# Kernel tuning notes

Hardware: AMD Instinct MI355X
Metric: run time of the kernel (lower is better)

## Reference

```python
import jax, jax.numpy as jnp
from jax import lax

D_MODEL = 1024
BATCH = 2
SEQ = 8192
DEPTH = 2
DEC_BATCH = 32
DEC_SEQ = 32

A_HEADS = 8
A_HEAD_DIM = 64
DA = A_HEADS * A_HEAD_DIM
W_LORA = 64
A_LORA = 64
V_LORA = 32
G_LORA = 160
RWKV_COLS = 3 * DA + W_LORA + A_LORA + G_LORA
B_HEADS = 4
B_KEY_DIM = 128
B_VAL_DIM = 128
BK = B_HEADS * B_KEY_DIM
DB = B_HEADS * B_VAL_DIM
HGRN_COLS = 2 * BK + 2 * DB
GATE_COLS = 2 * D_MODEL
P_TOTAL = RWKV_COLS + HGRN_COLS + GATE_COLS
D_FF = 4 * D_MODEL
HGRN_BLOCK = 16
RMS_EPS = 1e-6
GN_EPS = 64e-5


def rmsnorm(x, w):
    xf = x.astype(jnp.float32)
    y = xf * lax.rsqrt(jnp.mean(xf * xf, axis=-1, keepdims=True) + RMS_EPS)
    return (y * w.astype(jnp.float32)).astype(x.dtype)


def rwkv7_recurrence(r, w, k, v, a, b, s0):
    f32 = jnp.float32
    xs = tuple(jnp.moveaxis(t.astype(f32), 1, 0) for t in (r, w, k, v, a, b))

    def step(s, inp):
        r_t, w_t, k_t, v_t, a_t, b_t = inp
        sa = jnp.einsum('bhvk,bhk->bhv', s, a_t)
        s = s * w_t[:, :, None, :] + sa[..., None] * b_t[:, :, None, :] + v_t[..., None] * k_t[:, :, None, :]
        return s, jnp.einsum('bhvk,bhk->bhv', s, r_t)

    s, ys = lax.scan(step, s0.astype(f32), xs)
    return jnp.moveaxis(ys, 0, 1), s


def hgrn2_chunked(q, k, v, logf, s0):
    f32 = jnp.float32
    bsz, t_len, n_h, _ = q.shape
    v_dim = v.shape[-1]
    pad = (-t_len) % HGRN_BLOCK

    def prep(t):
        t = jnp.pad(t.astype(f32), ((0, 0), (0, pad), (0, 0), (0, 0)))
        t = t.reshape(bsz, -1, HGRN_BLOCK, n_h, t.shape[-1])
        return jnp.transpose(t, (1, 0, 3, 2, 4))

    mask = jnp.tril(jnp.ones((HGRN_BLOCK, HGRN_BLOCK), dtype=bool))[:, :, None]

    def step(s, inp):
        qc, kc, vc, gc = inp
        g_cum = jnp.cumsum(gc, axis=2)
        diff = g_cum[:, :, :, None, :] - g_cum[:, :, None, :, :]
        decay = jnp.exp(jnp.where(mask, diff, -jnp.inf))
        att = jnp.einsum('bhtk,bhtsk,bhsk->bhts', qc, decay, kc)
        o = jnp.einsum('bhtk,bhkv->bhtv', qc * jnp.exp(g_cum), s) + jnp.einsum('bhts,bhsv->bhtv', att, vc)
        g_last = g_cum[:, :, -1:, :]
        s = jnp.exp(g_last[:, :, 0, :])[..., None] * s + jnp.einsum('bhsk,bhsv->bhkv', kc * jnp.exp(g_last - g_cum), vc)
        return s, o

    s, o = lax.scan(step, s0.astype(f32), (prep(q), prep(k), prep(v), prep(logf)))
    o = jnp.transpose(o, (1, 0, 3, 2, 4)).reshape(bsz, -1, n_h, v_dim)[:, :t_len]
    return o, s


def token_mixer(h, l, lb, shift_prev, s_rwkv, s_hgrn, v_first, p):
    f32 = jnp.float32
    bsz, t_len, _ = h.shape
    proj = h @ p['w_in'][l]
    rw = proj[..., :RWKV_COLS]
    hg = proj[..., RWKV_COLS:RWKV_COLS + HGRN_COLS]
    gates = jax.nn.sigmoid(proj[..., RWKV_COLS + HGRN_COLS:])

    prev = jnp.concatenate([shift_prev[:, None, :].astype(rw.dtype), rw[:, :-1]], axis=1)
    rw_mix = rw + (prev - rw) * p['rwkv_mu'][l]
    r, k, v, wl, al, gl = jnp.split(rw_mix, [DA, 2 * DA, 3 * DA, 3 * DA + W_LORA, 3 * DA + W_LORA + A_LORA], axis=-1)
    w_raw = (p['rwkv_w0'][l] + jnp.tanh(wl) @ p['rwkv_w2'][l]).astype(f32)
    decay = jnp.exp(-jnp.exp(-jax.nn.softplus(-w_raw) - 0.5))
    a = jax.nn.sigmoid((p['rwkv_a0'][l] + al @ p['rwkv_a2'][l]).astype(f32))
    g = jax.nn.sigmoid(gl) @ p['rwkv_g2'][l]
    if l == 0:
        v_first = v
    else:
        vg = jax.nn.sigmoid(p['rwkv_v0'][l - 1] + (v @ p['rwkv_vres_w1'][l - 1]) @ p['rwkv_vres_w2'][l - 1])
        v = v + (v_first - v) * vg

    def heads(t):
        return t.reshape(bsz, t_len, A_HEADS, A_HEAD_DIM).astype(f32)

    r_h, v_h, a_h, w_h = heads(r), heads(v), heads(a), heads(decay)
    kk = heads(k * p['rwkv_k_k'][l])
    kk = kk * lax.rsqrt(jnp.maximum(jnp.sum(kk * kk, axis=-1, keepdims=True), 1e-24))
    k_a = p['rwkv_k_a'][l].astype(f32).reshape(A_HEADS, A_HEAD_DIM)
    k_h = heads(k) * (1.0 + (a_h - 1.0) * k_a)
    y, s_rwkv_new = rwkv7_recurrence(r_h, w_h, k_h, v_h, -kk, kk * a_h, s_rwkv)
    g_mean = jnp.mean(y, axis=-1, keepdims=True)
    g_var = jnp.mean(jnp.square(y - g_mean), axis=-1, keepdims=True)
    y = (y - g_mean) * lax.rsqrt(g_var + GN_EPS) * p['rwkv_ln_w'][l].astype(f32).reshape(A_HEADS, A_HEAD_DIM) \
        + p['rwkv_ln_b'][l].astype(f32).reshape(A_HEADS, A_HEAD_DIM)
    y = y + jnp.sum(r_h * k_h * p['rwkv_r_k'][l].astype(f32), axis=-1, keepdims=True) * v_h
    y_a = (y.reshape(bsz, t_len, DA).astype(h.dtype) * g) @ p['w_out_a'][l]

    q, fz, i_in, og = jnp.split(hg, [BK, 2 * BK, 2 * BK + DB], axis=-1)
    f = lb + (1.0 - lb) * jax.nn.sigmoid(fz.astype(f32))

    def bheads(t, d):
        return t.reshape(bsz, t_len, B_HEADS, d)

    o, s_hgrn_new = hgrn2_chunked(bheads(jax.nn.silu(q), B_KEY_DIM), bheads(1.0 - f, B_KEY_DIM),
                                  bheads(i_in, B_VAL_DIM), bheads(jnp.log(f), B_KEY_DIM), s_hgrn)
    o = o * lax.rsqrt(jnp.mean(o * o, axis=-1, keepdims=True) + RMS_EPS)
    o = o.reshape(bsz, t_len, DB).astype(h.dtype) * p['hgrn_norm_w'][l] * jax.nn.silu(og)
    y_b = o @ p['w_out_b'][l]

    mix = (gates[..., :D_MODEL] * y_a + gates[..., D_MODEL:] * y_b) @ p['w_out'][l]
    return mix, v_first, rw[:, -1], s_rwkv_new.astype(h.dtype), s_hgrn_new.astype(h.dtype)


def trunk(x, state_shift, state_rwkv, state_hgrn, p):
    lb_soft = jax.nn.softmax(p['hgrn_lb_logits'].astype(jnp.float32), axis=0)
    lb_all = jnp.cumsum(lb_soft, axis=0) - lb_soft[0]
    v_first = None
    shifts, rwkv_states, hgrn_states = [], [], []
    for l in range(DEPTH):
        h = rmsnorm(x, p['norm_mix'][l])
        mix, v_first, sh, sa, sb = token_mixer(h, l, lb_all[l], state_shift[l], state_rwkv[l], state_hgrn[l], v_first, p)
        x = x + mix
        h = rmsnorm(x, p['norm_ffn'][l])
        x = x + jnp.square(jax.nn.relu(h @ p['w_ffn_up'][l])) @ p['w_ffn_down'][l]
        shifts.append(sh)
        rwkv_states.append(sa)
        hgrn_states.append(sb)
    y = rmsnorm(x, p['norm_final'])
    return y, jnp.stack(shifts), jnp.stack(rwkv_states), jnp.stack(hgrn_states)


def setup_inputs(seed: int = 0) -> dict:
    key = jax.random.key(seed)
    ks = iter(jax.random.split(key, 40))
    f32 = jnp.float32

    def nrm(shape, scale):
        return jax.random.normal(next(ks), shape, f32) * scale

    def gain(shape):
        return 1.0 + nrm(shape, 0.02)

    return {
        'x_prompt': nrm((BATCH, SEQ, D_MODEL), 1.0),
        'x_sample': nrm((DEC_BATCH, DEC_SEQ, D_MODEL), 1.0),
        'state_shift': nrm((DEPTH, DEC_BATCH, RWKV_COLS), 1.0),
        'state_rwkv': nrm((DEPTH, DEC_BATCH, A_HEADS, A_HEAD_DIM, A_HEAD_DIM), 0.2),
        'state_hgrn': nrm((DEPTH, DEC_BATCH, B_HEADS, B_KEY_DIM, B_VAL_DIM), 0.5),
        'norm_mix': gain((DEPTH, D_MODEL)),
        'w_in': nrm((DEPTH, D_MODEL, P_TOTAL), D_MODEL ** -0.5),
        'rwkv_mu': jax.random.uniform(next(ks), (DEPTH, RWKV_COLS), f32, 0.2, 0.8),
        'rwkv_w0': jax.random.uniform(next(ks), (DEPTH, DA), f32, -6.0, 1.0),
        'rwkv_w2': nrm((DEPTH, W_LORA, DA), 0.1 * W_LORA ** -0.5),
        'rwkv_a0': nrm((DEPTH, DA), 0.1),
        'rwkv_a2': nrm((DEPTH, A_LORA, DA), 0.1 * A_LORA ** -0.5),
        'rwkv_g2': nrm((DEPTH, G_LORA, DA), G_LORA ** -0.5),
        'rwkv_v0': 1.0 + nrm((DEPTH - 1, DA), 0.1),
        'rwkv_vres_w1': nrm((DEPTH - 1, DA, V_LORA), DA ** -0.5),
        'rwkv_vres_w2': nrm((DEPTH - 1, V_LORA, DA), 0.1 * V_LORA ** -0.5),
        'rwkv_k_k': 0.85 + nrm((DEPTH, DA), 0.02),
        'rwkv_k_a': gain((DEPTH, DA)),
        'rwkv_r_k': nrm((DEPTH, A_HEADS, A_HEAD_DIM), 0.1),
        'rwkv_ln_w': gain((DEPTH, DA)),
        'rwkv_ln_b': nrm((DEPTH, DA), 0.02),
        'hgrn_lb_logits': nrm((DEPTH, BK), 0.1),
        'hgrn_norm_w': gain((DEPTH, DB)),
        'w_out_a': nrm((DEPTH, DA, D_MODEL), DA ** -0.5),
        'w_out_b': nrm((DEPTH, DB, D_MODEL), DB ** -0.5),
        'w_out': nrm((DEPTH, D_MODEL, D_MODEL), D_MODEL ** -0.5),
        'norm_ffn': gain((DEPTH, D_MODEL)),
        'w_ffn_up': nrm((DEPTH, D_MODEL, D_FF), D_MODEL ** -0.5),
        'w_ffn_down': nrm((DEPTH, D_FF, D_MODEL), D_FF ** -0.5),
        'norm_final': gain((D_MODEL,)),
    }


def reference(x_prompt, x_sample, state_shift, state_rwkv, state_hgrn, norm_mix, w_in, rwkv_mu, rwkv_w0, rwkv_w2,
              rwkv_a0, rwkv_a2, rwkv_g2, rwkv_v0, rwkv_vres_w1, rwkv_vres_w2, rwkv_k_k, rwkv_k_a, rwkv_r_k,
              rwkv_ln_w, rwkv_ln_b, hgrn_lb_logits, hgrn_norm_w, w_out_a, w_out_b, w_out, norm_ffn, w_ffn_up,
              w_ffn_down, norm_final):
    p = dict(norm_mix=norm_mix, w_in=w_in, rwkv_mu=rwkv_mu, rwkv_w0=rwkv_w0, rwkv_w2=rwkv_w2, rwkv_a0=rwkv_a0,
             rwkv_a2=rwkv_a2, rwkv_g2=rwkv_g2, rwkv_v0=rwkv_v0, rwkv_vres_w1=rwkv_vres_w1,
             rwkv_vres_w2=rwkv_vres_w2, rwkv_k_k=rwkv_k_k, rwkv_k_a=rwkv_k_a, rwkv_r_k=rwkv_r_k,
             rwkv_ln_w=rwkv_ln_w, rwkv_ln_b=rwkv_ln_b, hgrn_lb_logits=hgrn_lb_logits, hgrn_norm_w=hgrn_norm_w,
             w_out_a=w_out_a, w_out_b=w_out_b, w_out=w_out, norm_ffn=norm_ffn, w_ffn_up=w_ffn_up,
             w_ffn_down=w_ffn_down, norm_final=norm_final)
    dt = x_prompt.dtype
    bp = x_prompt.shape[0]
    zero_shift = jnp.zeros((DEPTH, bp, RWKV_COLS), dt)
    zero_rwkv = jnp.zeros((DEPTH, bp, A_HEADS, A_HEAD_DIM, A_HEAD_DIM), dt)
    zero_hgrn = jnp.zeros((DEPTH, bp, B_HEADS, B_KEY_DIM, B_VAL_DIM), dt)
    y_prompt, shift_p, rwkv_p, hgrn_p = trunk(x_prompt, zero_shift, zero_rwkv, zero_hgrn, p)
    y_sample, shift_s, rwkv_s, hgrn_s = trunk(x_sample, state_shift, state_rwkv, state_hgrn, p)
    return (y_prompt, y_sample, shift_p, rwkv_p, hgrn_p, shift_s, rwkv_s, hgrn_s)
```

## Files before the change

### kernel.hip

```cpp
#include <hip/hip_runtime.h>
#include <hip/hip_cooperative_groups.h>
#include <cstdio>
namespace cg = cooperative_groups;
#define VRES 1
namespace pg8 {
#define PG8_LAS __attribute__((address_space(3)))
typedef unsigned short bf16_t;
typedef short bf16x8 __attribute__((ext_vector_type(8)));
typedef float f32x4 __attribute__((ext_vector_type(4)));
typedef unsigned u32x4 __attribute__((ext_vector_type(4)));
constexpr int BM = 256, BK = 64, HALF = 128, HTB = HALF * BK * 2  , STAGE_BYTES = 8 * HTB, NXCD = 8, WGM = 8;

__host__ __device__ __forceinline__ int lds_byte(int r, int c) { const int st = (r >> 4) * 2 + (c >> 5), rr = r & 15, cc = c & 31, ob = rr * 64 + cc * 2; return st * 1024 + (ob ^ (((ob >> 9) & 1) << 5)); }
__host__ __device__ __forceinline__ void stage_rc(int b, int& R, int& C) { const int st = b / 1024, sb = b % 1024, swz = sb ^ (((sb >> 9) & 1) << 5); R = (st >> 1) * 16 + swz / 64; C = (st & 1) * 32 + (swz % 64) / 2; }
__host__ __device__ __forceinline__ int perm32(int rho) { const int n = rho >> 4, i = rho & 15; return 8 * (i >> 2) + 4 * n + (i & 3); }

struct Unit { int pm, pn; };
struct Gemm { const bf16_t* A; const bf16_t* Bt; int M, N, K, ld; };

struct StaticOrder {
    int nM, nN, nwg, G, c;
    __host__ __device__ void init(int M, int N, int G_, int c_) { nM = M / BM; nN = N / BM; nwg = nM * nN; G = G_; c = c_; }
    __host__ __device__ bool next(int i, Unit& u) const {
        const long L = (long)i * G + c; if (L >= nwg) return false;
// ... 241 lines not shown
template <int ACC> struct EpiGate {
    static constexpr bool PERM = true, AFTER_DRAIN = false;
    bf16_t* M; const bf16_t* Tm; const float* rowss;
    __device__ __forceinline__ void operator()(const f32x4 (&acc)[2][2][4][2], const pg8::Unit& u, int wr, int wc, int fr, int fq) const {
        const int row0 = u.pm * 256 + wr * 64 + fr, col0 = u.pn * 256 + wc * 32 + 8 * fq;
#pragma unroll
        for (int ai = 0; ai < 2; ++ai)
#pragma unroll
            for (int m = 0; m < 4; ++m) {
                const int row = row0 + ai * 128 + m * 16;
                const float s = rstd_of(rowss, row);
#pragma unroll
                for (int bj = 0; bj < 2; ++bj) {
                    const size_t off = (size_t)row * 1024 + col0 + bj * 128;
                    const u32x4 tv = *(const u32x4*)(Tm + off);
                    u32x4 pv = (u32x4){0u, 0u, 0u, 0u};
                    if (ACC) pv = *(const u32x4*)(M + off);
                    const f32x4 a0 = acc[ai][bj][m][0] * s, a1 = acc[ai][bj][m][1] * s;
                    float o[8];
                    o[0] = sigm(a0[0]) * lo16(tv.x); o[1] = sigm(a0[1]) * hi16(tv.x); o[2] = sigm(a0[2]) * lo16(tv.y); o[3] = sigm(a0[3]) * hi16(tv.y);
                    o[4] = sigm(a1[0]) * lo16(tv.z); o[5] = sigm(a1[1]) * hi16(tv.z); o[6] = sigm(a1[2]) * lo16(tv.w); o[7] = sigm(a1[3]) * hi16(tv.w);
                    if (ACC) { o[0] += lo16(pv.x); o[1] += hi16(pv.x); o[2] += lo16(pv.y); o[3] += hi16(pv.y); o[4] += lo16(pv.z); o[5] += hi16(pv.z); o[6] += lo16(pv.w); o[7] += hi16(pv.w); }
                    u32x4 w; w.x = cvt_pk_bf16(o[0], o[1]); w.y = cvt_pk_bf16(o[2], o[3]); w.z = cvt_pk_bf16(o[4], o[5]); w.w = cvt_pk_bf16(o[6], o[7]);
                    *(u32x4*)(M + off) = w; } }
    }
};
struct EpiResid {
    static constexpr bool PERM = false, AFTER_DRAIN = false;
    float* X; bf16_t* XB; float* rowss_out; const float* Xp0; const float* Xs0;
    __device__ __forceinline__ void operator()(const f32x4 (&acc)[2][2][4][2], const pg8::Unit& u, int wr, int wc, int fr, int fq) const {
        const int row0 = u.pm * 256 + wr * 64 + fr, col0 = u.pn * 256 + wc * 32 + 4 * fq;
#pragma unroll
        for (int ai = 0; ai < 2; ++ai)
#pragma unroll
            for (int m = 0; m < 4; ++m) {
                const int row = row0 + ai * 128 + m * 16;
                float* xp = X + (size_t)row * 1024 + col0; bf16_t* bp = XB + (size_t)row * 1024 + col0;
                const float* xi = Xp0 ? (row < T_P ? Xp0 + (size_t)row * 1024 + col0 : Xs0 + (size_t)(row - T_P) * 1024 + col0) : xp;
                float ss = 0.f;
#pragma unroll
                for (int bj = 0; bj < 2; ++bj)
#pragma unroll
                    for (int n = 0; n < 2; ++n) {
                        f32x4 xv = *(const f32x4*)(xi + bj * 128 + n * 16) + acc[ai][bj][m][n];
                        *(f32x4*)(xp + bj * 128 + n * 16) = xv;
                        ss += (xv[0] * xv[0] + xv[1] * xv[1]) + (xv[2] * xv[2] + xv[3] * xv[3]);
                        u32x2 w; w.x = cvt_pk_bf16(xv[0], xv[1]); w.y = cvt_pk_bf16(xv[2], xv[3]);
                        *(u32x2*)(bp + bj * 128 + n * 16) = w; }
                ss += __shfl_xor(ss, 16); ss += __shfl_xor(ss, 32);
                if (fq == 0) atomicAdd(rowss_out + row, ss); }
    }
};
template <class Epi> __device__ __forceinline__ void run_gemm(LAS unsigned char* lds, const bf16_t* A, const bf16_t* Bt, int N, int K, const Epi& E) {
    pg8::StaticOrder S; S.init(T_ALL, N, (int)gridDim.x, bidx());
    pg8::Gemm g; g.A = A; g.Bt = Bt; g.M = T_ALL; g.N = N; g.K = K; g.ld = K;
    pg8::gemm_phase<Epi, pg8::StaticOrder, false>(lds, g, S, E, nullptr);
}


struct OneUnit { int pm, pn, valid;
    __device__ bool next(int i, pg8::Unit& u) const { if (i != 0 || !valid) return false; u.pm = pm; u.pn = pn; return true; }
    __device__ __forceinline__ void a_ready(const pg8::Unit&) const {}
    __device__ __forceinline__ void done(const pg8::Unit&) const {} };
struct EpiPartial {
    static constexpr bool PERM = false, AFTER_DRAIN = false;
    float* PART;
    __device__ __forceinline__ void operator()(const f32x4 (&acc)[2][2][4][2], const pg8::Unit& u, int wr, int wc, int fr, int fq) const {
        const int row0 = (u.pm - 64) * 256 + wr * 64 + fr, col0 = u.pn * 256 + wc * 32 + 4 * fq;
#pragma unroll
        for (int ai = 0; ai < 2; ++ai)
#pragma unroll
            for (int m = 0; m < 4; ++m) { float* xp = PART + (size_t)(row0 + ai * 128 + m * 16) * 1024 + col0;
#pragma unroll
                for (int bj = 0; bj < 2; ++bj)
#pragma unroll
                    for (int n = 0; n < 2; ++n) *(f32x4*)(xp + bj * 128 + n * 16) = acc[ai][bj][m][n]; }
    }
};
constexpr size_t OFF_PART = OFF_B + 4 * SLOT;
__device__ __forceinline__ void run_ffn_down(LAS unsigned char* lds, const bf16_t* HID, const bf16_t* WDN, const EpiResid& E, float* PART) {
    { pg8::StaticOrder S; S.init(T_P, 1024, (int)gridDim.x, bidx());
      pg8::Gemm g; g.A = HID; g.Bt = WDN; g.M = T_P; g.N = 1024; g.K = 4096; g.ld = 4096;
      pg8::gemm_phase<EpiResid, pg8::StaticOrder, false>(lds, g, S, E, nullptr); }
    { const int t = bidx(); OneUnit S; S.valid = t < 64; const int sl = t & 3, u = (t >> 2) & 15; S.pm = 64 + (u >> 2); S.pn = u & 3;
      pg8::Gemm g; g.A = HID + sl * 1024; g.Bt = WDN + sl * 1024; g.M = T_ALL; g.N = 1024; g.K = 1024; g.ld = 4096;
      EpiPartial EA; EA.PART = PART + (size_t)sl * 1024 * 1024;
      pg8::gemm_phase<EpiPartial, OneUnit, false>(lds, g, S, EA, nullptr); }
}
__device__ void finalize_sample(const Ctx& p, float* rowss_out) {
    unsigned char* ws = uptr(p.ws); bf16_t* XB = (bf16_t*)(ws + OFF_XB); const float* PART = (const float*)(ws + OFF_PART);
    const int tid = tidx(); const int wave = __builtin_amdgcn_readfirstlane(tid >> 6), lane = tid & 63;
    for (int row = T_P + bidx() * 8 + wave; row < T_ALL; row += gridDim.x * 8) {
        float* src = p.out + (size_t)row * 1024; const float* pr = PART + (size_t)(row - T_P) * 1024; float ss = 0.f;
#pragma unroll
        for (int i = 0; i < 4; ++i) { const int c = i * 256 + lane * 4; float4 v = *(const float4*)(src + c);
#pragma unroll
            for (int sl = 0; sl < 4; ++sl) { const float4 q = *(const float4*)(pr + (size_t)sl * 1024 * 1024 + c); v.x += q.x; v.y += q.y; v.z += q.z; v.w += q.w; }
            *(float4*)(src + c) = v;
            ss += v.x * v.x + v.y * v.y + v.z * v.z + v.w * v.w; u32x2 w; w.x = cvt_pk_bf16(v.x, v.y); w.y = cvt_pk_bf16(v.z, v.w); *(u32x2*)(XB + (size_t)row * 1024 + c) = w; }
        ss = wsum(ss); if (lane == 0) rowss_out[row] = ss;
    }
}
__device__ void conv_T(const float* __restrict__ src, int ld, int s0, int cnt, int K, const float* __restrict__ scale, bf16_t* __restrict__ dst, int d0, LAS unsigned char* lds) {
    LAS float* ts = (LAS float*)lds;
    const int tid = tidx(); const int nkt = K / 256, ntile = (cnt / 32) * nkt;
    for (int tile = bidx(); tile < ntile; tile += gridDim.x) {
        const int n0 = (tile / nkt) * 32, k0 = (tile % nkt) * 256;
        { const int kk = tid >> 3, nq = tid & 7; float4 v[4]; float sc[4];
#pragma unroll
          for (int r = 0; r < 4; ++r) { v[r] = *(const float4*)(src + (size_t)(k0 + r * 64 + kk) * ld + s0 + n0 + nq * 4); sc[r] = scale ? scale[k0 + r * 64 + kk] : 1.0f; }
#pragma unroll
          for (int r = 0; r < 4; ++r) { LAS float* q = ts + (nq * 4) * 257 + r * 64 + kk; q[0] = v[r].x * sc[r]; q[257] = v[r].y * sc[r]; q[514] = v[r].z * sc[r]; q[771] = v[r].w * sc[r]; } }
        __syncthreads();
        { const int n = tid >> 4, kq = tid & 15;
#pragma unroll
          for (int r = 0; r < 4; ++r) { const LAS float* q = ts + n * 257 + r * 64 + kq * 4; u32x2 w; w.x = cvt_pk_bf16(q[0], q[1]); w.y = cvt_pk_bf16(q[2], q[3]);
            *(u32x2*)(dst + (size_t)(d0 + n0 + n) * K + k0 + r * 64 + kq * 4) = w; } }
        __syncthreads();
    }
}
__device__ void conv_small(const float* __restrict__ src, int ld, int cnt, int K, bf16_t* __restrict__ dst) {
    for (int i = bidx() * 512 + tidx(); i < cnt * K; i += gridDim.x * 512) { const int c = i / K, j = i % K; dst[i] = f2bf(src[(size_t)j * ld + c]); }
}
__device__ void phase_convert_early(const Ctx& p, int l, LAS unsigned char* lds) {
    unsigned char* ws = uptr(p.ws);
    const float* win = INP(p, 6) + (size_t)l * 1024 * 5920; const float* nm = INP(p, 5) + l * 1024;
    conv_T(win, 5920, 0, 1824, 1024, nm, (bf16_t*)(ws + OFF_WRW), 0, lds);
    { u32x4* z = (u32x4*)(ws + OFF_WRW + (size_t)1824 * 1024 * 2); const int n = 224 * 1024 * 2 / 16;
      unsigned zz = 0u; asm volatile("" : "+v"(zz));
      for (int i = bidx() * 512 + tidx(); i < n; i += gridDim.x * 512) z[i] = (u32x4){zz, zz, zz, zz}; }
    conv_T(win, 5920, 1824, 2048, 1024, nm, (bf16_t*)(ws + OFF_WHG), 0, lds);
    conv_small(INP(p, 9) + (size_t)l * 64 * 512, 512, 512, 64, (bf16_t*)(ws + OFF_SM + SM_W2T));
    conv_small(INP(p, 11) + (size_t)l * 64 * 512, 512, 512, 64, (bf16_t*)(ws + OFF_SM + SM_A2T));
    conv_small(INP(p, 12) + (size_t)l * 160 * 512, 512, 512, 160, (bf16_t*)(ws + OFF_SM + SM_G2T));
    if (l == 1) {
        conv_small(INP(p, 14), 32, 32, 512, (bf16_t*)(ws + OFF_SM + SM_V1T));
        conv_small(INP(p, 15), 512, 512, 32, (bf16_t*)(ws + OFF_SM + SM_V2T));
    }
}
__device__ void phase_convert_late(const Ctx& p, int l, LAS unsigned char* lds) {
    unsigned char* ws = uptr(p.ws);
    const float* win = INP(p, 6) + (size_t)l * 1024 * 5920; const float* nm = INP(p, 5) + l * 1024;
    conv_T(win, 5920, 3872, 1024, 1024, nm, (bf16_t*)(ws + OFF_WGA), 0, lds);
    conv_T(win, 5920, 4896, 1024, 1024, nm, (bf16_t*)(ws + OFF_WGB), 0, lds);
    conv_T(INP(p, 23) + (size_t)l * 512 * 1024, 1024, 0, 1024, 512, nullptr, (bf16_t*)(ws + OFF_WOA), 0, lds);
    conv_T(INP(p, 24) + (size_t)l * 512 * 1024, 1024, 0, 1024, 512, nullptr, (bf16_t*)(ws + OFF_WOB), 0, lds);
    conv_T(INP(p, 25) + (size_t)l * 1024 * 1024, 1024, 0, 1024, 1024, nullptr, (bf16_t*)(ws + OFF_WO), 0, lds);
    conv_T(INP(p, 27) + (size_t)l * 1024 * 4096, 4096, 0, 4096, 1024, INP(p, 26) + l * 1024, (bf16_t*)(ws + OFF_WUP), 0, lds);
    conv_T(INP(p, 28) + (size_t)l * 4096 * 1024, 1024, 0, 1024, 4096, nullptr, (bf16_t*)(ws + OFF_WDN), 0, lds);
}
__device__ void phase_x0(const Ctx& p) {
    const int tid = tidx(); const int wave = __builtin_amdgcn_readfirstlane(tid >> 6), lane = tid & 63;
    unsigned char* ws = uptr(p.ws);
    float* rowss = (float*)(ws + OFF_SM + SM_ROWSS); bf16_t* XB = (bf16_t*)(ws + OFF_XB);
    for (int row = bidx() * 8 + wave; row < T_ALL; row += gridDim.x * 8) {
        const float* src = row < T_P ? INP(p, 0) + (size_t)row * 1024 : INP(p, 1) + (size_t)(row - T_P) * 1024;
        float ss = 0.f;
#pragma unroll
        for (int i = 0; i < 4; ++i) { const int c = i * 256 + lane * 4; const float4 v = *(const float4*)(src + c);
            ss += v.x * v.x + v.y * v.y + v.z * v.z + v.w * v.w; u32x2 w; w.x = cvt_pk_bf16(v.x, v.y); w.y = cvt_pk_bf16(v.z, v.w); *(u32x2*)(XB + (size_t)row * 1024 + c) = w; }
        ss = wsum(ss); if (lane == 0) rowss[row] = ss;
    }
    for (int i = bidx() * 512 + tidx(); i < 4 * T_ALL; i += gridDim.x * 512) rowss[T_ALL + i] = 0.f;
}
__device__ __forceinline__ u32x2 pack4(float a, float b, float c, float d) { u32x2 w; w.x = cvt_pk_bf16(a, b); w.y = cvt_pk_bf16(c, d); return w; }
__device__ void phase_prep(const Ctx& p, int l, LAS unsigned char* lds) {
    constexpr int MXS = 1832, MIDS = 40;
    unsigned char* ws = uptr(p.ws);
    const bf16_t* PR = (const bf16_t*)(ws + OFF_A);
    LAS bf16_t* MX = (LAS bf16_t*)lds; LAS bf16_t* MID = (LAS bf16_t*)(lds + 32 * MXS * 2);
    const int tid = tidx(); const int wave = __builtin_amdgcn_readfirstlane(tid >> 6), lane = tid & 63, fr = lane & 15, fq = lane >> 4;
    const float* mu = INP(p, 7) + l * 1824;
    const bf16_t* w2T = (const bf16_t*)(ws + OFF_SM + SM_W2T); const bf16_t* a2T = (const bf16_t*)(ws + OFF_SM + SM_A2T); const bf16_t* g2T = (const bf16_t*)(ws + OFF_SM + SM_G2T);
    const bf16_t* v1T = (const bf16_t*)(ws + OFF_SM + SM_V1T); const bf16_t* v2T = (const bf16_t*)(ws + OFF_SM + SM_V2T);
    bf16_t* oR = (bf16_t*)(ws + OFF_B); bf16_t* oV = (bf16_t*)(l == 0 ? ws + OFF_V0 : ws + OFF_B + SLOT); bf16_t* oE = (bf16_t*)(ws + OFF_B + 2 * SLOT);
    bf16_t* oK = (bf16_t*)(ws + OFF_B + 3 * SLOT); bf16_t* oA = (bf16_t*)(ws + OFF_B + 4 * SLOT); bf16_t* oB = (bf16_t*)(ws + OFF_B + 5 * SLOT);
    bf16_t* oG = (bf16_t*)(ws + OFF_G); const bf16_t* V0 = (const bf16_t*)(ws + OFF_V0);
    float* bonus = (float*)(ws + OFF_SM + SM_BONUS);
    const float* w0 = INP(p, 8) + l * 512; const float* a0 = INP(p, 10) + l * 512; const float* kkp = INP(p, 16) + l * 512; const float* kap = INP(p, 17) + l * 512; const float* rkp = INP(p, 18) + l * 512;
    const float* v0p = INP(p, 13);
    for (int ti = bidx(); ti < T_ALL / 32; ti += gridDim.x) {
        const int t0 = ti * 32;
        if (tid < 456) {
            const int cgp = tid % 228, rh = tid / 228, c0 = cgp * 8, rstart = rh * 16;
            float prev[8], m8[8];
            { const float4 a = *(const float4*)(mu + c0), b = *(const float4*)(mu + c0 + 4); m8[0] = a.x; m8[1] = a.y; m8[2] = a.z; m8[3] = a.w; m8[4] = b.x; m8[5] = b.y; m8[6] = b.z; m8[7] = b.w; }
            const bool seq_start = (rh == 0) && (t0 >= T_P || (t0 % 8192) == 0);
            if (seq_start) {
                if (t0 >= T_P) { const float* sp = INP(p, 2) + ((size_t)l * 32 + (t0 - T_P) / 32) * 1824 + c0;
#pragma unroll
                    for (int j = 0; j < 8; ++j) prev[j] = sp[j]; }
                else {
#pragma unroll
                    for (int j = 0; j < 8; ++j) prev[j] = 0.f; }
            } else {
                const u32x4 w = *(const u32x4*)(PR + (size_t)(t0 + rstart - 1) * 2048 + c0);
                prev[0] = lo16(w.x); prev[1] = hi16(w.x); prev[2] = lo16(w.y); prev[3] = hi16(w.y); prev[4] = lo16(w.z); prev[5] = hi16(w.z); prev[6] = lo16(w.w); prev[7] = hi16(w.w);
            }
            const int fn = c0 < 1536 ? 0 : (c0 < 1600 ? 1 : (c0 < 1664 ? 0 : 2));
#pragma unroll 1
            for (int r8 = 0; r8 < 16; r8 += 8) {
            u32x4 wrow[8];
#pragma unroll
            for (int r = 0; r < 8; ++r) wrow[r] = *(const u32x4*)(PR + (size_t)(t0 + rstart + r8 + r) * 2048 + c0);
#pragma unroll
            for (int rr = 0; rr < 8; ++rr) {
                const int r = r8 + rr; const u32x4 w = wrow[rr];
                float cur[8], o[8];
                cur[0] = lo16(w.x); cur[1] = hi16(w.x); cur[2] = lo16(w.y); cur[3] = hi16(w.y); cur[4] = lo16(w.z); cur[5] = hi16(w.z); cur[6] = lo16(w.w); cur[7] = hi16(w.w);
#pragma unroll
                for (int j = 0; j < 8; ++j) { float x = cur[j] + (prev[j] - cur[j]) * m8[j]; if (fn == 1) x = tanh_fast(x); else if (fn == 2) x = sigm(x); o[j] = x; prev[j] = cur[j]; }
                u32x4 q; q.x = cvt_pk_bf16(o[0], o[1]); q.y = cvt_pk_bf16(o[2], o[3]); q.z = cvt_pk_bf16(o[4], o[5]); q.w = cvt_pk_bf16(o[6], o[7]);
                *(LAS u32x4*)(MX + (rstart + r) * MXS + c0) = q;
            }
            }
            if (rh == 1) {
                const bool last = t0 >= T_P || ((t0 + 32) % 8192) == 0;
                if (last) { float* dst = t0 >= T_P ? p.out + O_SHS + ((size_t)l * 32 + (t0 - T_P) / 32) * 1824 + c0 : p.out + O_SHP + ((size_t)l * 2 + t0 / 8192) * 1824 + c0;
#pragma unroll
                    for (int j = 0; j < 8; ++j) dst[j] = prev[j]; }
            }
        }
        __syncthreads();
        if (l == 1 && VRES && VRES != 2) {
            if (wave < 4) {
                const int tt = wave & 1, ot = wave >> 1; f32x4 acc = (f32x4){0.f, 0.f, 0.f, 0.f};
#pragma unroll 4
                for (int ks = 0; ks < 16; ++ks) {
                    const bf16x8 X = *(const bf16x8*)(v1T + (ot * 16 + fr) * 512 + ks * 32 + fq * 8);
                    const bf16x8 Y = *(const LAS bf16x8*)(MX + (tt * 16 + fr) * MXS + 1024 + ks * 32 + fq * 8);
                    acc = __builtin_amdgcn_mfma_f32_16x16x32_bf16(X, Y, acc, 0, 0, 0); }
                *(LAS u32x2*)(MID + (tt * 16 + fr) * MIDS + ot * 16 + 4 * fq) = pack4(acc[0], acc[1], acc[2], acc[3]);
// ... 352 lines not shown
    const float* PGC = (const float*)(ws + OFF_PGC); const bf16_t* OH1 = (const bf16_t*)(ws + OFF_B + 5 * SLOT);
    bf16_t* YB = (bf16_t*)(ws + OFF_B + SLOT);
    const int tid = tidx(); const int wave = __builtin_amdgcn_readfirstlane(tid >> 6), lane = tid & 63, fr = lane & 15, fq = lane >> 4;
    const float* nw = INP(p, 22) + l * 512;
    constexpr int QS = 136;
    LAS bf16_t* QT = (LAS bf16_t*)(lds + wave * 16384);
    for (int item = bidx() * 8 + wave; item < 2048; item += gridDim.x * 8) {
        const int tq = item & 3, idx = item >> 2, h = idx & 3, c = (idx >> 2) & 63, b = idx >> 8;
        const float lbl = lb_of(p, l, h * 128 + lane), lbh = lb_of(p, l, h * 128 + 64 + lane);
        const int tbase = b * 8192 + c * 128 + tq * 32;
        float rl = 1.f, rh = 1.f;
        if (tq) { rl = PGC[(size_t)idx * 384 + (tq - 1) * 128 + lane]; rh = PGC[(size_t)idx * 384 + (tq - 1) * 128 + 64 + lane]; }
        const bf16_t* row = PH + (size_t)tbase * 2048 + h * 128 + lane;
#pragma unroll 1
        for (int t8 = 0; t8 < 32; t8 += 8) {
            unsigned short rq[8][4];
#pragma unroll
            for (int j = 0; j < 8; ++j) { const bf16_t* r = row + (size_t)(t8 + j) * 2048; rq[j][0] = r[0]; rq[j][1] = r[64]; rq[j][2] = r[512]; rq[j][3] = r[576]; }
#pragma unroll
            for (int j = 0; j < 8; ++j) {
                const float ql = bf2f(rq[j][0]), qh = bf2f(rq[j][1]);
                rl *= lbl + (1.0f - lbl) * sigm(bf2f(rq[j][2])); rh *= lbh + (1.0f - lbh) * sigm(bf2f(rq[j][3]));
                QT[(t8 + j) * QS + lane] = f2bf(ql * sigm(ql) * rl); QT[(t8 + j) * QS + 64 + lane] = f2bf(qh * sigm(qh) * rh);
            }
        }
        f32x4 acc[8][2];
        const float* sb = UCH + (size_t)idx * 16384 + fr;
#pragma unroll
        for (int vt = 0; vt < 8; ++vt) {
            acc[vt][0] = (f32x4){0.f, 0.f, 0.f, 0.f}; acc[vt][1] = (f32x4){0.f, 0.f, 0.f, 0.f};
#pragma unroll
            for (int ks = 0; ks < 4; ++ks) {
                const float* sp = sb + (size_t)(ks * 32 + fq * 8) * 128 + vt * 16;
                u32x4 w; w.x = cvt_pk_bf16(sp[0], sp[128]); w.y = cvt_pk_bf16(sp[256], sp[384]); w.z = cvt_pk_bf16(sp[512], sp[640]); w.w = cvt_pk_bf16(sp[768], sp[896]);
                const bf16x8 X = __builtin_bit_cast(bf16x8, w);
                acc[vt][0] = __builtin_amdgcn_mfma_f32_16x16x32_bf16(X, *(const LAS bf16x8*)(QT + fr * QS + ks * 32 + fq * 8), acc[vt][0], 0, 0, 0);
                acc[vt][1] = __builtin_amdgcn_mfma_f32_16x16x32_bf16(X, *(const LAS bf16x8*)(QT + (16 + fr) * QS + ks * 32 + fq * 8), acc[vt][1], 0, 0, 0);
            }
        }
#pragma unroll
        for (int tt = 0; tt < 2; ++tt) {
            const int t = tbase + tt * 16 + fr;
            const bf16_t* op = OH + (size_t)t * 512 + h * 128 + 4 * fq; const bf16_t* op1 = OH1 + (size_t)t * 512 + h * 128 + 4 * fq; const bf16_t* gp = PH + (size_t)t * 2048 + 1536 + h * 128 + 4 * fq;
            float o[8][4]; float ss = 0.f;
#pragma unroll
            for (int vt = 0; vt < 8; ++vt) { const u32x2 ow = *(const u32x2*)(op + vt * 16), ox = *(const u32x2*)(op1 + vt * 16);
                o[vt][0] = acc[vt][tt][0] + (lo16(ow.x) + lo16(ox.x)); o[vt][1] = acc[vt][tt][1] + (hi16(ow.x) + hi16(ox.x)); o[vt][2] = acc[vt][tt][2] + (lo16(ow.y) + lo16(ox.y)); o[vt][3] = acc[vt][tt][3] + (hi16(ow.y) + hi16(ox.y));
                ss += (o[vt][0] * o[vt][0] + o[vt][1] * o[vt][1]) + (o[vt][2] * o[vt][2] + o[vt][3] * o[vt][3]); }
            ss += __shfl_xor(ss, 16); ss += __shfl_xor(ss, 32);
            const float rs = rsqrtf(ss * (1.0f / 128.0f) + 1e-6f);
#pragma unroll
            for (int vt = 0; vt < 8; ++vt) { const u32x2 gw = *(const u32x2*)(gp + vt * 16); const float4 n4 = *(const float4*)(nw + h * 128 + vt * 16 + 4 * fq);
                const float g4[4] = {lo16(gw.x), hi16(gw.x), lo16(gw.y), hi16(gw.y)}, nn[4] = {n4.x, n4.y, n4.z, n4.w}; float r[4];
#pragma unroll
                for (int e = 0; e < 4; ++e) r[e] = o[vt][e] * rs * nn[e] * g4[e] * sigm(g4[e]);
                *(u32x2*)(YB + (size_t)t * 512 + h * 128 + vt * 16 + 4 * fq) = pack4(r[0], r[1], r[2], r[3]); }
        }
    }
    if (wave == 0) {
        for (int item = bidx(); item < 128; item += gridDim.x) {
            const int s = item >> 2, h = item & 3;
            const float nw0 = nw[h * 128 + lane], nw1 = nw[h * 128 + 64 + lane];
#pragma unroll 4
            for (int tt = 0; tt < 32; ++tt) {
                const int t = T_P + s * 32 + tt;
                const float o0 = bf2f(OH[(size_t)t * 512 + h * 128 + lane]) + bf2f(OH1[(size_t)t * 512 + h * 128 + lane]), o1 = bf2f(OH[(size_t)t * 512 + h * 128 + 64 + lane]) + bf2f(OH1[(size_t)t * 512 + h * 128 + 64 + lane]);
                const float g0 = bf2f(PH[(size_t)t * 2048 + 1536 + h * 128 + lane]), g1 = bf2f(PH[(size_t)t * 2048 + 1536 + h * 128 + 64 + lane]);
                const float rs = rsqrtf(wsum_fast(o0 * o0 + o1 * o1) * (1.0f / 128.0f) + 1e-6f);
                YB[(size_t)t * 512 + h * 128 + lane] = f2bf(o0 * rs * nw0 * g0 * sigm(g0));
                YB[(size_t)t * 512 + h * 128 + 64 + lane] = f2bf(o1 * rs * nw1 * g1 * sigm(g1));
            }
        }
    }
}
__device__ void phase_final(const Ctx& p) {
    const int tid = tidx(); const int wave = __builtin_amdgcn_readfirstlane(tid >> 6), lane = tid & 63;
    const float* nf = INP(p, 29); const float* PART = (const float*)(uptr(p.ws) + OFF_PART);
    for (int row = bidx() * 8 + wave; row < T_ALL; row += gridDim.x * 8) {
        float* xp = p.out + (size_t)row * 1024; float4 v[4]; float ss = 0.f;
#pragma unroll
        for (int i = 0; i < 4; ++i) { v[i] = *(const float4*)(xp + i * 256 + lane * 4);
            if (row >= T_P) { const float* pr = PART + (size_t)(row - T_P) * 1024 + i * 256 + lane * 4;
#pragma unroll
                for (int sl = 0; sl < 4; ++sl) { const float4 q = *(const float4*)(pr + (size_t)sl * 1024 * 1024); v[i].x += q.x; v[i].y += q.y; v[i].z += q.z; v[i].w += q.w; } }
            ss += v[i].x * v[i].x + v[i].y * v[i].y + v[i].z * v[i].z + v[i].w * v[i].w; }
        const float s = rsqrtf(wsum(ss) * (1.0f / 1024.0f) + 1e-6f);
#pragma unroll
        for (int i = 0; i < 4; ++i) { const int c = i * 256 + lane * 4; const float4 w = *(const float4*)(nf + c);
            v[i].x *= s * w.x; v[i].y *= s * w.y; v[i].z *= s * w.z; v[i].w *= s * w.w; *(float4*)(xp + c) = v[i]; }
    }
}
#define VRES 1
#define GEMM_PRO unsigned char* ws = uptr(p.ws); float* rowss = (float*)(ws + OFF_SM + SM_ROWSS); bf16_t* XB = (bf16_t*)(ws + OFF_XB); \
    const float* rs_mix = rowss + (size_t)(2 * l) * T_ALL; float* rs_ffn = rowss + (size_t)(2 * l + 1) * T_ALL; float* rs_next = rowss + (size_t)(2 * l + 2) * T_ALL; (void)rs_mix; (void)rs_ffn; (void)rs_next; (void)XB
__global__ void __launch_bounds__(512, 2) mega_fwd(Params prm) {
    extern __shared__ __attribute__((aligned(16))) unsigned char lds_raw[];
    LAS unsigned char* lds = (LAS unsigned char*)lds_raw;
    cg::grid_group grid = cg::this_grid();
    Ctx p; p.ws = prm.ws; p.out = prm.out;
    { unsigned long long* tb = (unsigned long long*)(prm.ws + OFF_SM + SM_TBL + (size_t)blockIdx.x * 256);
      if (threadIdx.x == 0) {
#define TB(i) tb[i] = (unsigned long long)prm.in[i];
          TB(0) TB(1) TB(2) TB(3) TB(4) TB(5) TB(6) TB(7) TB(8) TB(9) TB(10) TB(11) TB(12) TB(13) TB(14) TB(15) TB(16) TB(17) TB(18) TB(19) TB(20) TB(21) TB(22) TB(23) TB(24) TB(25) TB(26) TB(27) TB(28) TB(29)
#undef TB
      }
      __threadfence_block(); __syncthreads();
      p.tbl = tb; }
    volatile LAS unsigned* xst = (volatile LAS unsigned*)(lds + 131072);
    if (threadIdx.x < 2) xst[threadIdx.x] = 0u;
    __syncthreads();
    XcdBarrier xb = xcd_barrier_post((unsigned*)(prm.ws + OFF_SM + SM_BAR), xst);
    grid.sync();
    phase_x0(p);
#pragma unroll 1
    for (int ph = 0; ph < 28; ++ph) {
        const int l = ph >= 14 ? 1 : 0, k = ph - 14 * l;
        switch (k) {
        case 0: if (l == 1) { GEMM_PRO; finalize_sample(p, rowss + (size_t)2 * T_ALL); } phase_convert_early(p, l, lds); break;
        case 1: { GEMM_PRO; EpiBf<0> E; E.O = (bf16_t*)(ws + OFF_A); E.ldc = 2048; E.rowss = rs_mix; run_gemm(lds, XB, (const bf16_t*)(ws + OFF_WRW), 2048, 1024, E); } break;
        case 2: phase_prep(p, l, lds); break;
        case 3: phase_rwkv_scan(p, l, lds); break;
        case 4: phase_rwkv_chain(p, l); break;
        case 5: phase_rwkv_fix(p, l); break;
        case 6: { GEMM_PRO; EpiBf<0> E; E.O = (bf16_t*)(ws + OFF_A); E.ldc = 2048; E.rowss = rs_mix; run_gemm(lds, XB, (const bf16_t*)(ws + OFF_WHG), 2048, 1024, E); } break;
        case 7: phase_hgrn_scan(p, l, lds); break;
        case 8: phase_hgrn_chain(p, l); phase_convert_late(p, l, lds); break;
        case 9: phase_hgrn_fix(p, l, lds); break;
        case 10: {
            GEMM_PRO; bf16_t* TA = (bf16_t*)(ws + OFF_A); bf16_t* TB = (bf16_t*)(ws + OFF_A + 34 * MiB);
            { EpiBf<2> E; E.O = TA; E.ldc = 1024; E.rowss = nullptr; run_gemm(lds, (const bf16_t*)(ws + OFF_B), (const bf16_t*)(ws + OFF_WOA), 1024, 512, E); }
            { EpiGate<0> E; E.M = TA; E.Tm = TA; E.rowss = rs_mix; run_gemm(lds, XB, (const bf16_t*)(ws + OFF_WGA), 1024, 1024, E); }
            { EpiBf<2> E; E.O = TB; E.ldc = 1024; E.rowss = nullptr; run_gemm(lds, (const bf16_t*)(ws + OFF_B + SLOT), (const bf16_t*)(ws + OFF_WOB), 1024, 512, E); }
            { EpiGate<1> E; E.M = TA; E.Tm = TB; E.rowss = rs_mix; run_gemm(lds, XB, (const bf16_t*)(ws + OFF_WGB), 1024, 1024, E); }
        } break;
        case 11: { GEMM_PRO; EpiResid E; E.X = p.out; E.XB = XB; E.rowss_out = rs_ffn; E.Xp0 = l == 0 ? INP(p, 0) : nullptr; E.Xs0 = l == 0 ? INP(p, 1) : nullptr; run_gemm(lds, (const bf16_t*)(ws + OFF_A), (const bf16_t*)(ws + OFF_WO), 1024, 1024, E); } break;
        case 12: { GEMM_PRO; EpiBf<1> E; E.O = (bf16_t*)(ws + OFF_A); E.ldc = 4096; E.rowss = rs_ffn; run_gemm(lds, XB, (const bf16_t*)(ws + OFF_WUP), 4096, 1024, E); } break;
        default: { GEMM_PRO; EpiResid E; E.X = p.out; E.XB = XB; E.rowss_out = rs_next; E.Xp0 = nullptr; E.Xs0 = nullptr; run_ffn_down(lds, (const bf16_t*)(ws + OFF_A), (const bf16_t*)(ws + OFF_WDN), E, (float*)(ws + OFF_PART)); } break;
        }
        xcd_barrier(xb);
    }
    phase_final(p);
}

extern "C" void kernel_launch(void* const* d_in, const int* in_sizes, int n_in, void* d_out, int out_size, void* d_ws, size_t ws_size, hipStream_t stream) {
    constexpr int LDS_BYTES = 131072 + 64;
    static int grid_blocks = 0;
    if (grid_blocks == 0) {
        int dev = 0, cus = 0, per_cu = 0;
        hipGetDevice(&dev);
        hipDeviceGetAttribute(&cus, hipDeviceAttributeMultiprocessorCount, dev);
        hipFuncSetAttribute((const void*)mega_fwd, hipFuncAttributeMaxDynamicSharedMemorySize, LDS_BYTES);
        hipOccupancyMaxActiveBlocksPerMultiprocessor(&per_cu, (const void*)mega_fwd, 512, LDS_BYTES);
        if (per_cu < 1) per_cu = 1;
        grid_blocks = cus;
        if (n_in != 30 || ws_size < WS_NEED) { fprintf(stderr, "kernel_launch: unexpected n_in %d / ws_size %zu\n", n_in, ws_size); }
    }
    if (hipMemsetAsync((unsigned char*)d_ws + OFF_SM + SM_BAR, 0, XCD_BAR_WORDS * 4, stream) != hipSuccess) fprintf(stderr, "memset failed\n");
    Params p{};
    for (int i = 0; i < 30; ++i) p.in[i] = (const float*)d_in[i];
    p.out = (float*)d_out; p.ws = (unsigned char*)d_ws;
    void* args[] = {&p};
    hipError_t e = hipLaunchCooperativeKernel((const void*)mega_fwd, dim3(grid_blocks), dim3(512), args, LDS_BYTES, stream);
    if (e != hipSuccess) fprintf(stderr, "cooperative launch failed: %s (grid %d)\n", hipGetErrorString(e), grid_blocks);
}
```

Before: 3.082 ms.

## Overlap weight conversion with GEMM phases and split sample FFN-down into eight K-slices

```diff
diff --git a/kernel.hip b/kernel.hip
--- a/kernel.hip
+++ b/kernel.hip
@@ -347,8 +347,8 @@
     { pg8::StaticOrder S; S.init(T_P, 1024, (int)gridDim.x, bidx());
       pg8::Gemm g; g.A = HID; g.Bt = WDN; g.M = T_P; g.N = 1024; g.K = 4096; g.ld = 4096;
       pg8::gemm_phase<EpiResid, pg8::StaticOrder, false>(lds, g, S, E, nullptr); }
-    { const int t = bidx(); OneUnit S; S.valid = t < 64; const int sl = t & 3, u = (t >> 2) & 15; S.pm = 64 + (u >> 2); S.pn = u & 3;
-      pg8::Gemm g; g.A = HID + sl * 1024; g.Bt = WDN + sl * 1024; g.M = T_ALL; g.N = 1024; g.K = 1024; g.ld = 4096;
+    { const int t = bidx(); OneUnit S; S.valid = t < 128; const int sl = t & 7, u = (t >> 3) & 15; S.pm = 64 + (u >> 2); S.pn = u & 3;
+      pg8::Gemm g; g.A = HID + sl * 512; g.Bt = WDN + sl * 512; g.M = T_ALL; g.N = 1024; g.K = 512; g.ld = 4096;
       EpiPartial EA; EA.PART = PART + (size_t)sl * 1024 * 1024;
       pg8::gemm_phase<EpiPartial, OneUnit, false>(lds, g, S, EA, nullptr); }
 }
@@ -360,16 +360,17 @@
 #pragma unroll
         for (int i = 0; i < 4; ++i) { const int c = i * 256 + lane * 4; float4 v = *(const float4*)(src + c);
 #pragma unroll
-            for (int sl = 0; sl < 4; ++sl) { const float4 q = *(const float4*)(pr + (size_t)sl * 1024 * 1024 + c); v.x += q.x; v.y += q.y; v.z += q.z; v.w += q.w; }
+            for (int sl = 0; sl < 8; ++sl) { const float4 q = *(const float4*)(pr + (size_t)sl * 1024 * 1024 + c); v.x += q.x; v.y += q.y; v.z += q.z; v.w += q.w; }
             *(float4*)(src + c) = v;
             ss += v.x * v.x + v.y * v.y + v.z * v.z + v.w * v.w; u32x2 w; w.x = cvt_pk_bf16(v.x, v.y); w.y = cvt_pk_bf16(v.z, v.w); *(u32x2*)(XB + (size_t)row * 1024 + c) = w; }
         ss = wsum(ss); if (lane == 0) rowss_out[row] = ss;
     }
 }
-__device__ void conv_T(const float* __restrict__ src, int ld, int s0, int cnt, int K, const float* __restrict__ scale, bf16_t* __restrict__ dst, int d0, LAS unsigned char* lds) {
+__device__ void conv_T(const float* __restrict__ src, int ld, int s0, int cnt, int K, const float* __restrict__ scale, bf16_t* __restrict__ dst, int d0, LAS unsigned char* lds, int vb, int nvb) {
     LAS float* ts = (LAS float*)lds;
     const int tid = tidx(); const int nkt = K / 256, ntile = (cnt / 32) * nkt;
-    for (int tile = bidx(); tile < ntile; tile += gridDim.x) {
+    if (vb < 0) return;
+    for (int tile = vb; tile < ntile; tile += nvb) {
         const int n0 = (tile / nkt) * 32, k0 = (tile % nkt) * 256;
         { const int kk = tid >> 3, nq = tid & 7; float4 v[4]; float sc[4];
 #pragma unroll
@@ -384,35 +385,36 @@
         __syncthreads();
     }
 }
-__device__ void conv_small(const float* __restrict__ src, int ld, int cnt, int K, bf16_t* __restrict__ dst) {
-    for (int i = bidx() * 512 + tidx(); i < cnt * K; i += gridDim.x * 512) { const int c = i / K, j = i % K; dst[i] = f2bf(src[(size_t)j * ld + c]); }
-}
-__device__ void phase_convert_early(const Ctx& p, int l, LAS unsigned char* lds) {
+__device__ void conv_small(const float* __restrict__ src, int ld, int cnt, int K, bf16_t* __restrict__ dst, int vb, int nvb) {
+    if (vb < 0) return;
+    for (int i = vb * 512 + tidx(); i < cnt * K; i += nvb * 512) { const int c = i / K, j = i % K; dst[i] = f2bf(src[(size_t)j * ld + c]); }
+}
+__device__ void phase_convert_early(const Ctx& p, int l, LAS unsigned char* lds, int vb, int nvb) {
     unsigned char* ws = uptr(p.ws);
     const float* win = INP(p, 6) + (size_t)l * 1024 * 5920; const float* nm = INP(p, 5) + l * 1024;
-    conv_T(win, 5920, 0, 1824, 1024, nm, (bf16_t*)(ws + OFF_WRW), 0, lds);
+    conv_T(win, 5920, 0, 1824, 1024, nm, (bf16_t*)(ws + OFF_WRW), 0, lds, vb, nvb);
     { u32x4* z = (u32x4*)(ws + OFF_WRW + (size_t)1824 * 1024 * 2); const int n = 224 * 1024 * 2 / 16;
       unsigned zz = 0u; asm volatile("" : "+v"(zz));
-      for (int i = bidx() * 512 + tidx(); i < n; i += gridDim.x * 512) z[i] = (u32x4){zz, zz, zz, zz}; }
-    conv_T(win, 5920, 1824, 2048, 1024, nm, (bf16_t*)(ws + OFF_WHG), 0, lds);
-    conv_small(INP(p, 9) + (size_t)l * 64 * 512, 512, 512, 64, (bf16_t*)(ws + OFF_SM + SM_W2T));
-    conv_small(INP(p, 11) + (size_t)l * 64 * 512, 512, 512, 64, (bf16_t*)(ws + OFF_SM + SM_A2T));
-    conv_small(INP(p, 12) + (size_t)l * 160 * 512, 512, 512, 160, (bf16_t*)(ws + OFF_SM + SM_G2T));
+      if (vb >= 0) for (int i = vb * 512 + tidx(); i < n; i += nvb * 512) z[i] = (u32x4){zz, zz, zz, zz}; }
+    conv_T(win, 5920, 1824, 2048, 1024, nm, (bf16_t*)(ws + OFF_WHG), 0, lds, vb, nvb);
+    conv_small(INP(p, 9) + (size_t)l * 64 * 512, 512, 512, 64, (bf16_t*)(ws + OFF_SM + SM_W2T), vb, nvb);
+    conv_small(INP(p, 11) + (size_t)l * 64 * 512, 512, 512, 64, (bf16_t*)(ws + OFF_SM + SM_A2T), vb, nvb);
+    conv_small(INP(p, 12) + (size_t)l * 160 * 512, 512, 512, 160, (bf16_t*)(ws + OFF_SM + SM_G2T), vb, nvb);
     if (l == 1) {
-        conv_small(INP(p, 14), 32, 32, 512, (bf16_t*)(ws + OFF_SM + SM_V1T));
-        conv_small(INP(p, 15), 512, 512, 32, (bf16_t*)(ws + OFF_SM + SM_V2T));
-    }
-}
-__device__ void phase_convert_late(const Ctx& p, int l, LAS unsigned char* lds) {
+        conv_small(INP(p, 14), 32, 32, 512, (bf16_t*)(ws + OFF_SM + SM_V1T), vb, nvb);
+        conv_small(INP(p, 15), 512, 512, 32, (bf16_t*)(ws + OFF_SM + SM_V2T), vb, nvb);
+    }
+}
+__device__ void phase_convert_late(const Ctx& p, int l, LAS unsigned char* lds, int vb, int nvb) {
     unsigned char* ws = uptr(p.ws);
     const float* win = INP(p, 6) + (size_t)l * 1024 * 5920; const float* nm = INP(p, 5) + l * 1024;
-    conv_T(win, 5920, 3872, 1024, 1024, nm, (bf16_t*)(ws + OFF_WGA), 0, lds);
-    conv_T(win, 5920, 4896, 1024, 1024, nm, (bf16_t*)(ws + OFF_WGB), 0, lds);
-    conv_T(INP(p, 23) + (size_t)l * 512 * 1024, 1024, 0, 1024, 512, nullptr, (bf16_t*)(ws + OFF_WOA), 0, lds);
-    conv_T(INP(p, 24) + (size_t)l * 512 * 1024, 1024, 0, 1024, 512, nullptr, (bf16_t*)(ws + OFF_WOB), 0, lds);
-    conv_T(INP(p, 25) + (size_t)l * 1024 * 1024, 1024, 0, 1024, 1024, nullptr, (bf16_t*)(ws + OFF_WO), 0, lds);
-    conv_T(INP(p, 27) + (size_t)l * 1024 * 4096, 4096, 0, 4096, 1024, INP(p, 26) + l * 1024, (bf16_t*)(ws + OFF_WUP), 0, lds);
-    conv_T(INP(p, 28) + (size_t)l * 4096 * 1024, 1024, 0, 1024, 4096, nullptr, (bf16_t*)(ws + OFF_WDN), 0, lds);
+    conv_T(win, 5920, 3872, 1024, 1024, nm, (bf16_t*)(ws + OFF_WGA), 0, lds, vb, nvb);
+    conv_T(win, 5920, 4896, 1024, 1024, nm, (bf16_t*)(ws + OFF_WGB), 0, lds, vb, nvb);
+    conv_T(INP(p, 23) + (size_t)l * 512 * 1024, 1024, 0, 1024, 512, nullptr, (bf16_t*)(ws + OFF_WOA), 0, lds, vb, nvb);
+    conv_T(INP(p, 24) + (size_t)l * 512 * 1024, 1024, 0, 1024, 512, nullptr, (bf16_t*)(ws + OFF_WOB), 0, lds, vb, nvb);
+    conv_T(INP(p, 25) + (size_t)l * 1024 * 1024, 1024, 0, 1024, 1024, nullptr, (bf16_t*)(ws + OFF_WO), 0, lds, vb, nvb);
+    conv_T(INP(p, 27) + (size_t)l * 1024 * 4096, 4096, 0, 4096, 1024, INP(p, 26) + l * 1024, (bf16_t*)(ws + OFF_WUP), 0, lds, vb, nvb);
+    conv_T(INP(p, 28) + (size_t)l * 4096 * 1024, 1024, 0, 1024, 4096, nullptr, (bf16_t*)(ws + OFF_WDN), 0, lds, vb, nvb);
 }
 __device__ void phase_x0(const Ctx& p) {
     const int tid = tidx(); const int wave = __builtin_amdgcn_readfirstlane(tid >> 6), lane = tid & 63;
@@ -931,7 +933,7 @@
         for (int i = 0; i < 4; ++i) { v[i] = *(const float4*)(xp + i * 256 + lane * 4);
             if (row >= T_P) { const float* pr = PART + (size_t)(row - T_P) * 1024 + i * 256 + lane * 4;
 #pragma unroll
-                for (int sl = 0; sl < 4; ++sl) { const float4 q = *(const float4*)(pr + (size_t)sl * 1024 * 1024); v[i].x += q.x; v[i].y += q.y; v[i].z += q.z; v[i].w += q.w; } }
+                for (int sl = 0; sl < 8; ++sl) { const float4 q = *(const float4*)(pr + (size_t)sl * 1024 * 1024); v[i].x += q.x; v[i].y += q.y; v[i].z += q.z; v[i].w += q.w; } }
             ss += v[i].x * v[i].x + v[i].y * v[i].y + v[i].z * v[i].z + v[i].w * v[i].w; }
         const float s = rsqrtf(wsum(ss) * (1.0f / 1024.0f) + 1e-6f);
 #pragma unroll
@@ -965,15 +967,16 @@
     for (int ph = 0; ph < 28; ++ph) {
         const int l = ph >= 14 ? 1 : 0, k = ph - 14 * l;
         switch (k) {
-        case 0: if (l == 1) { GEMM_PRO; finalize_sample(p, rowss + (size_t)2 * T_ALL); } phase_convert_early(p, l, lds); break;
+        case 0: if (l == 1) { GEMM_PRO; finalize_sample(p, rowss + (size_t)2 * T_ALL); } else phase_convert_early(p, 0, lds, bidx(), (int)gridDim.x); break;
         case 1: { GEMM_PRO; EpiBf<0> E; E.O = (bf16_t*)(ws + OFF_A); E.ldc = 2048; E.rowss = rs_mix; run_gemm(lds, XB, (const bf16_t*)(ws + OFF_WRW), 2048, 1024, E); } break;
         case 2: phase_prep(p, l, lds); break;
         case 3: phase_rwkv_scan(p, l, lds); break;
         case 4: phase_rwkv_chain(p, l); break;
         case 5: phase_rwkv_fix(p, l); break;
-        case 6: { GEMM_PRO; EpiBf<0> E; E.O = (bf16_t*)(ws + OFF_A); E.ldc = 2048; E.rowss = rs_mix; run_gemm(lds, XB, (const bf16_t*)(ws + OFF_WHG), 2048, 1024, E); } break;
+        case 6: { GEMM_PRO; EpiBf<0> E; E.O = (bf16_t*)(ws + OFF_A); E.ldc = 2048; E.rowss = rs_mix; run_gemm(lds, XB, (const bf16_t*)(ws + OFF_WHG), 2048, 1024, E);
+                  { const int b = bidx(); phase_convert_late(p, l, lds, b >= 32 ? b - 32 : -1, (int)gridDim.x - 32); } } break;
         case 7: phase_hgrn_scan(p, l, lds); break;
-        case 8: phase_hgrn_chain(p, l); phase_convert_late(p, l, lds); break;
+        case 8: phase_hgrn_chain(p, l); break;
         case 9: phase_hgrn_fix(p, l, lds); break;
         case 10: {
             GEMM_PRO; bf16_t* TA = (bf16_t*)(ws + OFF_A); bf16_t* TB = (bf16_t*)(ws + OFF_A + 34 * MiB);
@@ -982,7 +985,8 @@
             { EpiBf<2> E; E.O = TB; E.ldc = 1024; E.rowss = nullptr; run_gemm(lds, (const bf16_t*)(ws + OFF_B + SLOT), (const bf16_t*)(ws + OFF_WOB), 1024, 512, E); }
             { EpiGate<1> E; E.M = TA; E.Tm = TB; E.rowss = rs_mix; run_gemm(lds, XB, (const bf16_t*)(ws + OFF_WGB), 1024, 1024, E); }
         } break;
-        case 11: { GEMM_PRO; EpiResid E; E.X = p.out; E.XB = XB; E.rowss_out = rs_ffn; E.Xp0 = l == 0 ? INP(p, 0) : nullptr; E.Xs0 = l == 0 ? INP(p, 1) : nullptr; run_gemm(lds, (const bf16_t*)(ws + OFF_A), (const bf16_t*)(ws + OFF_WO), 1024, 1024, E); } break;
+        case 11: { GEMM_PRO; EpiResid E; E.X = p.out; E.XB = XB; E.rowss_out = rs_ffn; E.Xp0 = l == 0 ? INP(p, 0) : nullptr; E.Xs0 = l == 0 ? INP(p, 1) : nullptr; run_gemm(lds, (const bf16_t*)(ws + OFF_A), (const bf16_t*)(ws + OFF_WO), 1024, 1024, E);
+                   if (l == 0) { const int b = bidx(); phase_convert_early(p, 1, lds, b >= 16 ? b - 16 : -1, (int)gridDim.x - 16); } } break;
         case 12: { GEMM_PRO; EpiBf<1> E; E.O = (bf16_t*)(ws + OFF_A); E.ldc = 4096; E.rowss = rs_ffn; run_gemm(lds, XB, (const bf16_t*)(ws + OFF_WUP), 4096, 1024, E); } break;
         default: { GEMM_PRO; EpiResid E; E.X = p.out; E.XB = XB; E.rowss_out = rs_next; E.Xp0 = nullptr; E.Xs0 = nullptr; run_ffn_down(lds, (const bf16_t*)(ws + OFF_A), (const bf16_t*)(ws + OFF_WDN), E, (float*)(ws + OFF_PART)); } break;
         }
```

Result: no change. 3.036 ms (-1.5%).
